# Kernel tuning notes

Hardware: AMD Instinct MI355X
Metric: run time of the kernel (lower is better)

## Reference

```python
import jax, jax.numpy as jnp
from jax import lax


D_MODEL = 1024
BATCH = 8
SEQ = 2048
DEPTH = 2
DEC_BATCH = 128
DEC_SEQ = 1

CHUNK = 128
A_WIDTH = D_MODEL
A_HEADS = 8
A_HEAD_DIM = A_WIDTH // A_HEADS
B_WIDTH = D_MODEL
CONV_W = 3
FFN_HIDDEN = ((8 * D_MODEL // 3 + 255) // 256) * 256
EPS = 1e-6
IN_COLS = 2 * A_WIDTH + 3 * B_WIDTH + 2 * D_MODEL
SPLITS = (A_WIDTH, 2 * A_WIDTH, 2 * A_WIDTH + B_WIDTH, 2 * A_WIDTH + 2 * B_WIDTH,
          2 * A_WIDTH + 3 * B_WIDTH, 2 * A_WIDTH + 3 * B_WIDTH + D_MODEL)


def rms_norm(x, g):
    xf = x.astype(jnp.float32)
    y = xf * lax.rsqrt(jnp.mean(xf * xf, axis=-1, keepdims=True) + EPS)
    return (y * g.astype(jnp.float32)).astype(x.dtype)


def layer_norm(x, g, b):
    xf = x.astype(jnp.float32)
    mu = jnp.mean(xf, axis=-1, keepdims=True)
    xc = xf - mu
    y = xc * lax.rsqrt(jnp.mean(xc * xc, axis=-1, keepdims=True) + EPS)
    return (y * g.astype(jnp.float32) + b.astype(jnp.float32)).astype(x.dtype)


def chunk_spatial_mix(v, w_s, b_s):
    nb, t, _ = v.shape
    n = -(-t // CHUNK)
    pad = n * CHUNK - t
    vp = jnp.pad(v, ((0, 0), (0, pad), (0, 0))).reshape(nb, n, CHUNK, A_HEADS, A_HEAD_DIM)
    causal = jnp.tril(jnp.ones((CHUNK, CHUNK), dtype=bool))
    ws = jnp.where(causal[None], w_s, jnp.zeros((), w_s.dtype))
    mixed = jnp.einsum("hij,bnjhd->bnihd", ws, vp) + b_s.T[:, :, None]
    return mixed.reshape(nb, n * CHUNK, A_WIDTH)[:, :t]


def short_conv(xp, w):
    t = xp.shape[1] - (CONV_W - 1)
    out = xp[:, 0:t] * w[0]
    for k in range(1, CONV_W):
        out = out + xp[:, k:k + t] * w[k]
    return out


def hybrid_mixer(xn, conv_hist, w_in, sgu_ln_g, sgu_ln_b, w_s, b_s, conv_w, w_a_out, w_b_out, w_o):
    z = jnp.einsum("btd,dc->btc", xn, w_in)
    u, v, b_gate, c_gate, x_in, r_a, r_b = jnp.split(z, SPLITS, axis=-1)
    u = jax.nn.gelu(u)
    v = layer_norm(jax.nn.gelu(v), sgu_ln_g, sgu_ln_b)
    y_a = jnp.einsum("btc,cd->btd", u * chunk_spatial_mix(v, w_s, b_s), w_a_out)
    c_in = c_gate * x_in
    xp = jnp.concatenate([conv_hist.astype(c_in.dtype), c_in], axis=1)
    y_b = jnp.einsum("btc,cd->btd", b_gate * short_conv(xp, conv_w), w_b_out)
    h = jax.nn.sigmoid(r_a) * y_a + jax.nn.sigmoid(r_b) * y_b
    out = jnp.einsum("btd,de->bte", h, w_o)
    return out, xp[:, -(CONV_W - 1):], v


def swiglu(x, w_gate, w_up, w_down):
    g = jnp.einsum("btd,df->btf", x, w_gate)
    up = jnp.einsum("btd,df->btf", x, w_up)
    return jnp.einsum("btf,fd->btd", jax.nn.silu(g) * up, w_down)


def decoder_layer(x, conv_hist, mix_pre_g, mix_post_g, w_in, sgu_ln_g, sgu_ln_b, w_s, b_s, conv_w,
                  w_a_out, w_b_out, w_o, ffn_pre_g, ffn_post_g, w_gate, w_up, w_down):
    h, new_hist, v = hybrid_mixer(rms_norm(x, mix_pre_g), conv_hist, w_in, sgu_ln_g, sgu_ln_b,
                                  w_s, b_s, conv_w, w_a_out, w_b_out, w_o)
    x = x + rms_norm(h, mix_post_g)
    f = swiglu(rms_norm(x, ffn_pre_g), w_gate, w_up, w_down)
    x = x + rms_norm(f, ffn_post_g)
    return x, new_hist, v


def setup_inputs(seed: int = 0) -> dict:
    key = jax.random.key(seed)
    ks = jax.random.split(key, 24)
    f32 = jnp.float32
    nrm = lambda k, shape, s: (jax.random.normal(k, shape, f32) * s)
    gain = lambda k, shape: (1.0 + 0.05 * jax.random.normal(k, shape, f32))
    return {
        "x_prompt": nrm(ks[0], (BATCH, SEQ, D_MODEL), 1.0),
        "x_sample": nrm(ks[1], (DEC_BATCH, DEC_SEQ, D_MODEL), 1.0),
        "state_conv": nrm(ks[2], (DEPTH, DEC_BATCH, CONV_W - 1, B_WIDTH), 0.5),
        "mix_pre_g": gain(ks[3], (DEPTH, D_MODEL)),
        "mix_post_g": gain(ks[4], (DEPTH, D_MODEL)),
        "w_in": nrm(ks[5], (DEPTH, D_MODEL, IN_COLS), D_MODEL ** -0.5),
        "sgu_ln_g": gain(ks[6], (DEPTH, A_WIDTH)),
        "sgu_ln_b": nrm(ks[7], (DEPTH, A_WIDTH), 0.02),
        "w_s": nrm(ks[8], (DEPTH, A_HEADS, CHUNK, CHUNK), CHUNK ** -0.5),
        "b_s": 1.0 + nrm(ks[9], (DEPTH, A_HEADS, CHUNK), 0.1),
        "conv_w": nrm(ks[10], (DEPTH, CONV_W, B_WIDTH), CONV_W ** -0.5),
        "w_a_out": nrm(ks[11], (DEPTH, A_WIDTH, D_MODEL), A_WIDTH ** -0.5),
        "w_b_out": nrm(ks[12], (DEPTH, B_WIDTH, D_MODEL), B_WIDTH ** -0.5),
        "w_o": nrm(ks[13], (DEPTH, D_MODEL, D_MODEL), D_MODEL ** -0.5),
        "ffn_pre_g": gain(ks[14], (DEPTH, D_MODEL)),
        "ffn_post_g": gain(ks[15], (DEPTH, D_MODEL)),
        "w_gate": nrm(ks[16], (DEPTH, D_MODEL, FFN_HIDDEN), D_MODEL ** -0.5),
        "w_up": nrm(ks[17], (DEPTH, D_MODEL, FFN_HIDDEN), D_MODEL ** -0.5),
        "w_down": nrm(ks[18], (DEPTH, FFN_HIDDEN, D_MODEL), FFN_HIDDEN ** -0.5),
    }


def reference(x_prompt, x_sample, state_conv, mix_pre_g, mix_post_g, w_in, sgu_ln_g, sgu_ln_b, w_s,
              b_s, conv_w, w_a_out, w_b_out, w_o, ffn_pre_g, ffn_post_g, w_gate, w_up, w_down):
    xp_ = x_prompt
    xs_ = x_sample
    conv_prompt, conv_sample, chunk_v_sample = [], [], []
    for l in range(DEPTH):
        params = (mix_pre_g[l], mix_post_g[l], w_in[l], sgu_ln_g[l], sgu_ln_b[l], w_s[l], b_s[l],
                  conv_w[l], w_a_out[l], w_b_out[l], w_o[l], ffn_pre_g[l], ffn_post_g[l],
                  w_gate[l], w_up[l], w_down[l])
        hist0 = jnp.zeros((xp_.shape[0], CONV_W - 1, B_WIDTH), xp_.dtype)
        xp_, hp, _ = decoder_layer(xp_, hist0, *params)
        xs_, hs, vs = decoder_layer(xs_, state_conv[l], *params)
        conv_prompt.append(hp)
        conv_sample.append(hs)
        chunk_v_sample.append(vs)
    new_conv_prompt = jnp.stack(conv_prompt)
    new_conv_sample = jnp.stack(conv_sample)
    new_chunk_v_sample = jnp.stack(chunk_v_sample)
    return (xp_, xs_, new_conv_prompt, new_conv_sample, new_chunk_v_sample)
```

## Files before the change

### kernel.hip

```cpp
#include <hip/hip_runtime.h>
#include <cstdio>
#include <cstdint>

#define LAS __attribute__((address_space(3)))
#define GAS __attribute__((address_space(1)))
typedef unsigned short bf16_t;
typedef short bf16x8 __attribute__((ext_vector_type(8)));
typedef float f32x4 __attribute__((ext_vector_type(4)));
typedef float f32x2 __attribute__((ext_vector_type(2)));
typedef unsigned u32x4 __attribute__((ext_vector_type(4)));
typedef unsigned u32x2 __attribute__((ext_vector_type(2)));

constexpr int D = 1024, NPROMPT = 16384, NSAMP = 128, SEQ = 2048, NB = 8;
constexpr int M = NPROMPT + NSAMP;
constexpr int MP = 16640;
constexpr int INC = 7168, FF = 2816, NGU = 2 * FF;
constexpr int NA1 = 5120, NA2 = 2048;
constexpr float EPS = 1e-6f;
constexpr int NWAVES = 8;

constexpr size_t O_Y = 0, O_CP = (size_t)M * D, O_CS = O_CP + 2 * NB * 2 * D, O_V = O_CS + 2 * NSAMP * 2 * D, O_END = O_V + 2 * NSAMP * D;

constexpr size_t MiB = 1u << 20;
constexpr size_t WS_CTL = 0, CTL_ZERO_BYTES = 1 * MiB;
constexpr size_t WS_STATS = 1 * MiB;
constexpr size_t WS_W = 4 * MiB;
constexpr size_t W_IN = 0, W_AB = 14 * MiB, W_O = 18 * MiB, W_GU = 20 * MiB, W_DN = 31 * MiB, W_LAYER = 36 * MiB + MiB / 2;
constexpr size_t SLOT = (size_t)MP * D * 2;
constexpr size_t WS_S0 = WS_W + 2 * W_LAYER, WS_END = WS_S0 + 5 * SLOT;
constexpr int CW_BAR = 4096;

__device__ __forceinline__ unsigned cvt_pk_bf16(float lo, float hi) { unsigned r; asm volatile("v_cvt_pk_bf16_f32 %0, %1, %2" : "=v"(r) : "v"(lo), "v"(hi)); return r; }
__device__ __forceinline__ float bf_lo(unsigned w) { return __uint_as_float(w << 16); }
__device__ __forceinline__ float bf_hi(unsigned w) { return __uint_as_float(w & 0xffff0000u); }
__device__ __forceinline__ float fast_exp(float x) { return __builtin_amdgcn_exp2f(x * 1.44269504089f); }
__device__ __forceinline__ float sigmoidf_(float x) { return __builtin_amdgcn_rcpf(1.0f + fast_exp(-x)); }
__device__ __forceinline__ float gelu_tanh(float x) { const float u = x * (1.5957691216f + 0.0713548163f * x * x); return x * __builtin_amdgcn_rcpf(1.0f + fast_exp(-u)); }
__device__ __forceinline__ float wave_sum(float v) {
#pragma unroll
    for (int o = 1; o < 64; o <<= 1) v += __shfl_xor(v, o);
    return v;
}
#define LDS_WAIT() asm volatile("s_waitcnt lgkmcnt(0)" ::: "memory")
#define VM_WAIT() asm volatile("s_waitcnt vmcnt(0)" ::: "memory")

namespace pg8 {
constexpr int BM = 256, BK = 64, HALF = 128, HTB = HALF * BK * 2, STAGE_BYTES = 8 * HTB, NXCD = 8, WGM = 8;
__host__ __device__ __forceinline__ int lds_byte(int r, int c) { const int st = (r >> 4) * 2 + (c >> 5), rr = r & 15, cc = c & 31, ob = rr * 64 + cc * 2; return st * 1024 + (ob ^ (((ob >> 9) & 1) << 5)); }
__host__ __device__ __forceinline__ void stage_rc(int b, int& R, int& C) { const int st = b / 1024, sb = b % 1024, swz = sb ^ (((sb >> 9) & 1) << 5); R = (st >> 1) * 16 + swz / 64; C = (st & 1) * 32 + (swz % 64) / 2; }
__host__ __device__ __forceinline__ int perm32(int rho) { const int n = rho >> 4, i = rho & 15; return 8 * (i >> 2) + 4 * n + (i & 3); }

struct Unit { int pm, pn, part; };
struct Gemm { const bf16_t* A; const bf16_t* Bt; int lda, ldb, K, part_off; };

struct StaticOrder {
    int nM, nN, nwg, G, c;
    __host__ __device__ void init(int Mrows, int N, int G_, int c_) { nM = Mrows / BM; nN = N / BM; nwg = nM * nN; G = G_; c = c_; }
    __host__ __device__ bool next(int i, Unit& u) const {
        const long L = (long)i * G + c; if (L >= nwg) return false;
        int wgid = (int)L; { const int q = nwg / NXCD, r = nwg % NXCD, xcd = wgid % NXCD, off = wgid / NXCD; wgid = (xcd < r ? xcd * (q + 1) : r * (q + 1) + (xcd - r) * q) + off; }
        const int nig = WGM * nN, gid = wgid / nig, fm = gid * WGM, gsz = (nM - fm) < WGM ? (nM - fm) : WGM;
        u.pm = fm + ((wgid % nig) % gsz); u.pn = (wgid % nig) / gsz; u.part = 0; return true;
    }
};
struct PairOrder {
    StaticOrder S;
    __host__ __device__ bool next(int i, Unit& u) const { if (!S.next(i >> 1, u)) return false; u.part = i & 1; return true; }
};

typedef f32x4 Acc[2][2][4][2];

template <class Epi, class Sched>
__device__ __forceinline__ void gemm_phase(LAS unsigned char* lds, const Gemm g, const Sched& S, const Epi& E) {
    int tid_ = threadIdx.x; asm volatile("" : "+v"(tid_));
    const int tid = tid_, wid = __builtin_amdgcn_readfirstlane(tid >> 6), lane = tid & 63, wr = wid >> 2, wc = wid & 3, fr = lane & 15, fq = lane >> 4;
    const int K = g.K, nt = K / BK;
    unsigned voffA[2], voffB[2];
#pragma unroll
    for (int i = 0; i < 2; ++i) { int R, C; stage_rc(tid * 16 + i * 8192, R, C); const int Rb = (R & ~31) + perm32(R & 31);
        voffA[i] = (unsigned)(R * g.lda + C) * 2u; voffB[i] = (unsigned)(Rb * g.ldb + C) * 2u; }
    const size_t kstep = (size_t)(BK * 2);
    const size_t hstepA = (size_t)HALF * g.lda * 2, hstepB = (size_t)HALF * g.ldb * 2;
// ... 82 lines not shown

struct EpiPlain {
    bf16_t* O; int ldc;
    __device__ __forceinline__ void operator()(Acc& acc, const Unit& u, int wr, int wc, int fr, int fq) const {
        const int row0 = u.pm * BM + wr * 64 + fr, col0 = u.pn * BM + wc * 32 + 8 * fq;
#pragma unroll
        for (int ai = 0; ai < 2; ++ai)
#pragma unroll
            for (int m = 0; m < 4; ++m) { bf16_t* rowp = O + (size_t)(row0 + ai * HALF + m * 16) * ldc + col0;
#pragma unroll
                for (int bj = 0; bj < 2; ++bj) *(u32x4*)(rowp + bj * HALF) = pack8(acc[ai][bj][m][0], acc[ai][bj][m][1]); }
    }
};

struct EpiA1 {
    bf16_t* UB; bf16_t* GV; bf16_t* CIN; float* STATS; float* out_cp; float* out_cs;
    __device__ __forceinline__ void operator()(Acc& acc, const Unit& u, int wr, int wc, int fr, int fq) const {
        const int row0 = u.pm * BM + wr * 64 + fr, t = u.pn, cl = wc * 32 + 8 * fq;
        if (t < 4 || (t >= 8 && t < 12)) {
            const bool isu = t < 4; const int col0 = (isu ? t * 256 : 1024 + (t - 8) * 256) + cl;
#pragma unroll
            for (int ai = 0; ai < 2; ++ai)
#pragma unroll
                for (int m = 0; m < 4; ++m) { bf16_t* rowp = UB + (size_t)(row0 + ai * HALF + m * 16) * 2048 + col0;
#pragma unroll
                    for (int bj = 0; bj < 2; ++bj) { f32x4 v0 = acc[ai][bj][m][0], v1 = acc[ai][bj][m][1];
                        if (isu) {
#pragma unroll
                            for (int e = 0; e < 4; ++e) { v0[e] = gelu_tanh(v0[e]); v1[e] = gelu_tanh(v1[e]); } }
                        *(u32x4*)(rowp + bj * HALF) = pack8(v0, v1); } }
        } else if (t < 8) {
// ... 5 lines not shown
#pragma unroll
                    for (int bj = 0; bj < 2; ++bj) { f32x4 v0 = acc[ai][bj][m][0], v1 = acc[ai][bj][m][1];
#pragma unroll
                        for (int e = 0; e < 4; ++e) { v0[e] = gelu_tanh(v0[e]); v1[e] = gelu_tanh(v1[e]); s += v0[e] + v1[e]; q += v0[e] * v0[e] + v1[e] * v1[e]; }
                        *(u32x4*)(rowp + bj * HALF) = pack8(v0, v1); }
                    s += __shfl_xor(s, 16); s += __shfl_xor(s, 32); q += __shfl_xor(q, 16); q += __shfl_xor(q, 32);
                    if (fq == 0) *(f32x2*)(STATS + (size_t)row * 32 + ((t - 4) * 4 + wc) * 2) = (f32x2){s, q}; }
        } else {
            const int col0 = (t - 12) * 128 + cl;
#pragma unroll
            for (int ai = 0; ai < 2; ++ai)
#pragma unroll
                for (int m = 0; m < 4; ++m) { const int row = row0 + ai * HALF + m * 16;
                    const f32x4 p0 = acc[ai][0][m][0] * acc[ai][1][m][0], p1 = acc[ai][0][m][1] * acc[ai][1][m][1];
                    *(u32x4*)(CIN + (size_t)row * D + col0) = pack8(p0, p1);
                    if (row < NPROMPT) { const int tp = row & (SEQ - 1);
                        if (tp >= SEQ - 2) { float* o = out_cp + ((size_t)(row >> 11) * 2 + (tp - (SEQ - 2))) * D + col0; *(f32x4*)o = p0; *(f32x4*)(o + 4) = p1; } }
                    else if (row < M) { float* o = out_cs + ((size_t)(row - NPROMPT) * 2 + 1) * D + col0; *(f32x4*)o = p0; *(f32x4*)(o + 4) = p1; } }
        }
    }
};
struct EpiA2 {
    bf16_t* RATIO; bf16_t* SB;
    __device__ __forceinline__ void operator()(Acc& acc, const Unit& u, int wr, int wc, int fr, int fq) const {
        const int row0 = u.pm * BM + wr * 64 + fr, col0 = u.pn * 128 + wc * 32 + 8 * fq;
#pragma unroll
        for (int ai = 0; ai < 2; ++ai)
#pragma unroll
            for (int m = 0; m < 4; ++m) { const size_t off = (size_t)(row0 + ai * HALF + m * 16) * D + col0; f32x4 rt[2], sb[2];
#pragma unroll
                for (int n = 0; n < 2; ++n)
#pragma unroll
                    for (int e = 0; e < 4; ++e) { const float ea = 1.0f + fast_exp(-acc[ai][0][m][n][e]), eb = 1.0f + fast_exp(-acc[ai][1][m][n][e]); const float ra = __builtin_amdgcn_rcpf(ea);
// ... 85 lines not shown
            else XB_SPIN(xb_ld(&bar[XB_TOPGEN]) == tg, bar);
            __builtin_amdgcn_fence(__ATOMIC_ACQUIRE, "agent");
            xb_add(&bar[XB_XGEN(b.x)], 1u);
            asm volatile("s_waitcnt vmcnt(0)" ::: "memory");
        } else {
            XB_SPIN(xb_ld(&bar[XB_XGEN(b.x)]) == gen, bar);
            __builtin_amdgcn_fence(__ATOMIC_ACQUIRE, "agent");
            asm volatile("s_waitcnt vmcnt(0)" ::: "memory");
        }
    }
    __syncthreads();
}

constexpr int RING_BYTES = 131072, LDSCTL_OFF = RING_BYTES, MISC_OFF = LDSCTL_OFF + 320, LDS_BYTES = 147456;
struct Args { const float* in[19]; float* out; unsigned char* ws; };
struct Frame { LAS unsigned char* lds; int tid, lane, wave, G, bid; };
#define CAS __attribute__((address_space(4)))
typedef const CAS unsigned char* kptr_t;
__device__ __forceinline__ kptr_t kargs() { kptr_t p = (kptr_t)__builtin_amdgcn_kernarg_segment_ptr(); asm volatile("" : "+s"(p)); return p; }
__device__ __forceinline__ const float* inp(int i) { return *(const float* const CAS*)(kargs() + 8 * i); }
__device__ __forceinline__ float* outp() { return *(float* const CAS*)(kargs() + 8 * 19); }
__device__ __forceinline__ unsigned char* wsp() { return *(unsigned char* const CAS*)(kargs() + 8 * 20); }

__device__ __forceinline__ void transpose_item(const float* W, int N, int k0, int scol0, bf16_t* WT, int drow0, int ldk, int koff, LAS float* scr, int lane) {
#pragma unroll 8
    for (int i = 0; i < 32; ++i) { const int kk = 2 * i + (lane >> 5); scr[kk * 33 + (lane & 31)] = W[(size_t)(k0 + kk) * N + scol0 + (lane & 31)]; }
    LDS_WAIT(); asm volatile("" ::: "memory");
    const int c = lane & 7;
#pragma unroll
    for (int j = 0; j < 4; ++j) { const int n = (lane >> 3) + 8 * j; const LAS float* s = scr + (8 * c) * 33 + n;
        u32x4 o; o.x = cvt_pk_bf16(s[0 * 33], s[1 * 33]); o.y = cvt_pk_bf16(s[2 * 33], s[3 * 33]); o.z = cvt_pk_bf16(s[4 * 33], s[5 * 33]); o.w = cvt_pk_bf16(s[6 * 33], s[7 * 33]);
        *(u32x4*)(WT + (size_t)(drow0 + n) * ldk + koff + k0 + 8 * c) = o; }
    LDS_WAIT(); asm volatile("" ::: "memory");
}
__device__ __forceinline__ int win_src(int p) {
    const int t = p >> 8, r = p & 255;
    if (t < 12) return p;
    if (t < 20) { const int j = t - 12; return r < 128 ? 3072 + 128 * j + r : 4096 + 128 * j + (r - 128); }
    const int j = t - 20; return r < 128 ? 5120 + 128 * j + r : 6144 + 128 * j + (r - 128);
}
__device__ __forceinline__ void p0_weights(Frame& F) {
    LAS float* scr = (LAS float*)(F.lds + F.wave * 16384);
    const int gw = F.bid * NWAVES + F.wave, NGW = F.G * NWAVES;
    constexpr int I_IN = 16 * (INC / 32), I_SQ = 16 * (D / 32), I_GU = 16 * (NGU / 32), I_DN = (FF / 64) * (D / 32);
    constexpr int PER_LAYER = I_IN + 3 * I_SQ + I_GU + I_DN;
    for (int it = gw; it < 2 * PER_LAYER; it += NGW) {
        const int l = it / PER_LAYER; int r = it % PER_LAYER;
        unsigned char* wl = wsp() + WS_W + (size_t)l * W_LAYER;
        if (r < I_IN) { const int nb = r % (INC / 32), kb = r / (INC / 32); transpose_item(inp(5) + (size_t)l * D * INC, INC, 64 * kb, win_src(32 * nb), (bf16_t*)(wl + W_IN), 32 * nb, D, 0, scr, F.lane); continue; } r -= I_IN;
        if (r < I_SQ) { const int nb = r % 32, kb = r / 32; transpose_item(inp(11) + (size_t)l * D * D, D, 64 * kb, 32 * nb, (bf16_t*)(wl + W_AB), 32 * nb, 2048, 0, scr, F.lane); continue; } r -= I_SQ;
        if (r < I_SQ) { const int nb = r % 32, kb = r / 32; transpose_item(inp(12) + (size_t)l * D * D, D, 64 * kb, 32 * nb, (bf16_t*)(wl + W_AB), 32 * nb, 2048, 1024, scr, F.lane); continue; } r -= I_SQ;
        if (r < I_SQ) { const int nb = r % 32, kb = r / 32; transpose_item(inp(13) + (size_t)l * D * D, D, 64 * kb, 32 * nb, (bf16_t*)(wl + W_O), 32 * nb, D, 0, scr, F.lane); continue; } r -= I_SQ;
        if (r < I_GU) { const int nb = r % (NGU / 32), kb = r / (NGU / 32); const int p = 32 * nb, j = p >> 8, rr = p & 255;
            const float* W = (rr < 128 ? inp(16) : inp(17)) + (size_t)l * D * FF; const int sc = 128 * j + (rr & 127);
            transpose_item(W, FF, 64 * kb, sc, (bf16_t*)(wl + W_GU), p, D, 0, scr, F.lane); continue; } r -= I_GU;
        { const int nb = r % 32, kb = r / 32; transpose_item(inp(18) + (size_t)l * FF * D, D, 64 * kb, 32 * nb, (bf16_t*)(wl + W_DN), 32 * nb, FF, 0, scr, F.lane); }
    }
}

__device__ __forceinline__ void norm_phase(Frame& F, const bf16_t* src, const float* g_res, const float* xin_prompt, const float* xin_sample, float* xout, const float* g_next, bf16_t* xn) {
    int tid_ = threadIdx.x; asm volatile("" : "+v"(tid_));
    const int lane = tid_ & 63, wave = __builtin_amdgcn_readfirstlane(tid_ >> 6);
    const int gw = F.bid * NWAVES + wave, NGW = F.G * NWAVES;
    f32x4 gr[4], gn[4];
#pragma unroll
    for (int j = 0; j < 4; ++j) { gr[j] = g_res ? *(const f32x4*)(g_res + 4 * lane + 256 * j) : (f32x4){0.f, 0.f, 0.f, 0.f}; gn[j] = g_next ? *(const f32x4*)(g_next + 4 * lane + 256 * j) : (f32x4){0.f, 0.f, 0.f, 0.f}; }
    for (int row = gw; row < MP; row += NGW) {
        if (row >= M) { if (xn) {
#pragma unroll
                for (int j = 0; j < 4; ++j) *(u32x2*)(xn + (size_t)row * D + 4 * lane + 256 * j) = (u32x2){0u, 0u}; }
            continue; }
        const float* xr = row < NPROMPT ? xin_prompt + (size_t)row * D : xin_sample + (size_t)(row - NPROMPT) * D;
        f32x4 x[4];
#pragma unroll
        for (int j = 0; j < 4; ++j) x[j] = *(const f32x4*)(xr + 4 * lane + 256 * j);
        if (src) {
            f32x4 o[4]; float ss = 0.f;
#pragma unroll
            for (int j = 0; j < 4; ++j) { const u32x2 w = *(const u32x2*)(src + (size_t)row * D + 4 * lane + 256 * j); o[j] = (f32x4){bf_lo(w.x), bf_hi(w.x), bf_lo(w.y), bf_hi(w.y)};
                ss += (o[j][0] * o[j][0] + o[j][1] * o[j][1]) + (o[j][2] * o[j][2] + o[j][3] * o[j][3]); }
            const float rs = 1.0f / sqrtf(wave_sum(ss) * (1.0f / D) + EPS);
#pragma unroll
            for (int j = 0; j < 4; ++j) x[j] = x[j] + o[j] * rs * gr[j];
        }
        if (xout) {
#pragma unroll
// ... 15 lines not shown
    int tid_ = threadIdx.x; asm volatile("" : "+v"(tid_));
    const int tid = tid_, lane = tid & 63, wave = __builtin_amdgcn_readfirstlane(tid >> 6), h = F.bid & 7;
    bf16_t* UB = (bf16_t*)(wsp() + WS_S0); const bf16_t* GV = (const bf16_t*)(wsp() + WS_S0 + 2 * SLOT); const bf16_t* CIN = (const bf16_t*)(wsp() + WS_S0 + 3 * SLOT);
    const float* STATS = (const float*)(wsp() + WS_STATS);
    LAS bf16_t* WSl = (LAS bf16_t*)(F.lds + MX_WS); LAS bf16_t* VT = (LAS bf16_t*)(F.lds + MX_VT); LAS f32x2* ST = (LAS f32x2*)(F.lds + MX_ST);
    const float* Ws = inp(8) + ((size_t)l * 8 + h) * 128 * 128;
    for (int idx = tid; idx < 128 * 32; idx += NWAVES * 64) { const int i = idx >> 5, j4 = (idx & 31) * 4; const f32x4 w = *(const f32x4*)(Ws + i * 128 + j4);
        const float a = j4 + 0 <= i ? w[0] : 0.f, b = j4 + 1 <= i ? w[1] : 0.f, c = j4 + 2 <= i ? w[2] : 0.f, d = j4 + 3 <= i ? w[3] : 0.f;
        *(LAS u32x2*)(WSl + i * MP_PITCH + j4) = (u32x2){cvt_pk_bf16(a, b), cvt_pk_bf16(c, d)}; }
    const int d8 = tid & 15, cb = 128 * h + 8 * d8;
    float lg[8], lb[8], cw0[8], cw1[8], cw2[8];
#pragma unroll
    for (int e = 0; e < 8; ++e) { lg[e] = inp(6)[l * D + cb + e]; lb[e] = inp(7)[l * D + cb + e]; cw0[e] = inp(10)[(l * 3 + 0) * D + cb + e]; cw1[e] = inp(10)[(l * 3 + 1) * D + cb + e]; cw2[e] = inp(10)[(l * 3 + 2) * D + cb + e]; }
    const float ws00 = Ws[0], bs0 = inp(9)[((size_t)l * 8 + h) * 128];
    const int nchunk = NPROMPT / 128;
    for (int c = F.bid >> 3; c <= nchunk; c += F.G >> 3) {
        const bool samp = c == nchunk; if (samp && (F.bid >> 3) != 0) break;
        const int r0 = c * 128;
#pragma unroll
        for (int q = 0; q < 4; ++q) { const int j = (tid >> 4) + 32 * q, row = r0 + j;
            u32x4 o = {0u, 0u, 0u, 0u};
            if (row < M) {
                const u32x4 c2 = *(const u32x4*)(CIN + (size_t)row * D + cb); const u32x4 bg = *(const u32x4*)(UB + (size_t)row * 2048 + 1024 + cb);
                float x1[8], x0[8];
                if (!samp) { const int tp = row & (SEQ - 1); u32x4 c1 = {0u, 0u, 0u, 0u}, c0 = {0u, 0u, 0u, 0u};
                    if (tp >= 1) c1 = *(const u32x4*)(CIN + (size_t)(row - 1) * D + cb);
                    if (tp >= 2) c0 = *(const u32x4*)(CIN + (size_t)(row - 2) * D + cb);
                    x1[0] = bf_lo(c1.x); x1[1] = bf_hi(c1.x); x1[2] = bf_lo(c1.y); x1[3] = bf_hi(c1.y); x1[4] = bf_lo(c1.z); x1[5] = bf_hi(c1.z); x1[6] = bf_lo(c1.w); x1[7] = bf_hi(c1.w);
                    x0[0] = bf_lo(c0.x); x0[1] = bf_hi(c0.x); x0[2] = bf_lo(c0.y); x0[3] = bf_hi(c0.y); x0[4] = bf_lo(c0.z); x0[5] = bf_hi(c0.z); x0[6] = bf_lo(c0.w); x0[7] = bf_hi(c0.w);
                } else { const float* hs = inp(2) + (((size_t)l * NSAMP + (row - NPROMPT)) * 2) * D + cb; float* oc = outp() + O_CS + (((size_t)l * NSAMP + (row - NPROMPT)) * 2) * D + cb;
#pragma unroll
                    for (int e = 0; e < 8; ++e) { x0[e] = hs[e]; x1[e] = hs[D + e]; oc[e] = x1[e]; } }
                const float x2[8] = {bf_lo(c2.x), bf_hi(c2.x), bf_lo(c2.y), bf_hi(c2.y), bf_lo(c2.z), bf_hi(c2.z), bf_lo(c2.w), bf_hi(c2.w)};
                const float bgf[8] = {bf_lo(bg.x), bf_hi(bg.x), bf_lo(bg.y), bf_hi(bg.y), bf_lo(bg.z), bf_hi(bg.z), bf_lo(bg.w), bf_hi(bg.w)};
                float r[8];
#pragma unroll
                for (int e = 0; e < 8; ++e) r[e] = bgf[e] * (cw0[e] * x0[e] + cw1[e] * x1[e] + cw2[e] * x2[e]);
                o.x = cvt_pk_bf16(r[0], r[1]); o.y = cvt_pk_bf16(r[2], r[3]); o.z = cvt_pk_bf16(r[4], r[5]); o.w = cvt_pk_bf16(r[6], r[7]);
            }
            *(u32x4*)(UB + (size_t)row * 2048 + 1024 + cb) = o; }
        if (tid < 128) { const float* sp = STATS + (size_t)(r0 + tid) * 32; float s = 0.f, q = 0.f;
#pragma unroll
            for (int k = 0; k < 8; ++k) { const f32x4 p = *(const f32x4*)(sp + 4 * k); s += p[0] + p[2]; q += p[1] + p[3]; }
            const float mean = s * (1.0f / D), var = q * (1.0f / D) - mean * mean; ST[tid] = (f32x2){mean, 1.0f / sqrtf(var + EPS)}; }
        LDS_WAIT(); __syncthreads();
        if (!samp) {
#pragma unroll
            for (int q = 0; q < 4; ++q) { const int j = (tid >> 4) + 32 * q; const u32x4 g = *(const u32x4*)(GV + (size_t)(r0 + j) * D + cb); const f32x2 st = ST[j];
                const float xv[8] = {bf_lo(g.x), bf_hi(g.x), bf_lo(g.y), bf_hi(g.y), bf_lo(g.z), bf_hi(g.z), bf_lo(g.w), bf_hi(g.w)};
#pragma unroll
                for (int e = 0; e < 8; e += 2) { const float y0 = (xv[e] - st.x) * st.y * lg[e] + lb[e], y1 = (xv[e + 1] - st.x) * st.y * lg[e + 1] + lb[e + 1]; const unsigned w = cvt_pk_bf16(y0, y1);
                    VT[(8 * d8 + e) * MP_PITCH + j] = (bf16_t)(w & 0xffffu); VT[(8 * d8 + e + 1) * MP_PITCH + j] = (bf16_t)(w >> 16); } }
            LDS_WAIT(); __syncthreads();
            const int i0 = 16 * wave, fr = lane & 15, fq = lane >> 4; f32x4 acc[8];
#pragma unroll
            for (int db = 0; db < 8; ++db) acc[db] = (f32x4){0.f, 0.f, 0.f, 0.f};
            for (int k0 = 0; k0 <= i0 + 15; k0 += 32) { const bf16x8 wf = *(const LAS bf16x8*)(WSl + (i0 + fr) * MP_PITCH + k0 + 8 * fq);
#pragma unroll
// ... 9 lines not shown
                if (row < M) { const u32x4 g = *(const u32x4*)(GV + (size_t)row * D + cb); const u32x4 uw = *(const u32x4*)(UB + (size_t)row * 2048 + cb); const f32x2 st = ST[j];
                    const float xv[8] = {bf_lo(g.x), bf_hi(g.x), bf_lo(g.y), bf_hi(g.y), bf_lo(g.z), bf_hi(g.z), bf_lo(g.w), bf_hi(g.w)};
                    const float uf[8] = {bf_lo(uw.x), bf_hi(uw.x), bf_lo(uw.y), bf_hi(uw.y), bf_lo(uw.z), bf_hi(uw.z), bf_lo(uw.w), bf_hi(uw.w)};
                    float* ov = outp() + O_V + ((size_t)l * NSAMP + (row - NPROMPT)) * D + cb; float r[8];
#pragma unroll
                    for (int e = 0; e < 8; ++e) { const float y = (xv[e] - st.x) * st.y * lg[e] + lb[e]; ov[e] = y; r[e] = uf[e] * (ws00 * y + bs0); }
                    o.x = cvt_pk_bf16(r[0], r[1]); o.y = cvt_pk_bf16(r[2], r[3]); o.z = cvt_pk_bf16(r[4], r[5]); o.w = cvt_pk_bf16(r[6], r[7]); }
                *(u32x4*)(UB + (size_t)row * 2048 + cb) = o; }
        }
        __syncthreads();
    }
}

#define SLOTP(i) ((bf16_t*)(wsp() + WS_S0 + (size_t)(i) * SLOT))
#define WLP(l, off) ((const bf16_t*)(wsp() + WS_W + (size_t)(l) * W_LAYER + (off)))
__global__ void __launch_bounds__(NWAVES * 64, 2) fwd_kernel(Args args) {
    extern __shared__ __attribute__((aligned(16))) unsigned char lds_raw[];
    Frame F;
    F.lds = (LAS unsigned char*)lds_raw;
    F.tid = threadIdx.x; F.lane = F.tid & 63; F.wave = __builtin_amdgcn_readfirstlane(F.tid >> 6);
    F.G = gridDim.x; F.bid = blockIdx.x;
    volatile LAS unsigned* MISC = (volatile LAS unsigned*)(F.lds + MISC_OFF);
    for (int u = F.tid; u < (LDS_BYTES - LDSCTL_OFF) / 4; u += NWAVES * 64) ((LAS unsigned*)(F.lds + LDSCTL_OFF))[u] = 0u;
    __syncthreads();
    XcdBarrier bar = xcd_barrier_post((unsigned*)(wsp() + WS_CTL) + CW_BAR, MISC + 8);
#define GRID_BAR() xcd_barrier(bar)

    p0_weights(F);
    norm_phase(F, nullptr, nullptr, inp(0), inp(1), nullptr, inp(3), SLOTP(4));
    GRID_BAR();

    for (int l = 0; l < 2; ++l) {
        {
            pg8::Gemm g{SLOTP(4), WLP(l, W_IN), D, D, D, 0}; pg8::StaticOrder S; S.init(MP, NA1, F.G, F.bid);
            pg8::EpiA1 E{SLOTP(0), SLOTP(2), SLOTP(3), (float*)(wsp() + WS_STATS), outp() + O_CP + (size_t)l * NB * 2 * D, outp() + O_CS + (size_t)l * NSAMP * 2 * D};
            pg8::gemm_phase(F.lds, g, S, E);
        }
        GRID_BAR();
        mix_phase(F, l);
        GRID_BAR();
        {
            pg8::Gemm g{SLOTP(4), WLP(l, W_IN) + (size_t)NA1 * D, D, D, D, 0}; pg8::StaticOrder S; S.init(MP, NA2, F.G, F.bid);
            pg8::EpiA2 E{SLOTP(2), SLOTP(3)};
            pg8::gemm_phase(F.lds, g, S, E);
        }
        GRID_BAR();
        {
            pg8::Gemm g{SLOTP(0), WLP(l, W_AB), 2048, 2048, D, D}; pg8::PairOrder S; S.S.init(MP, D, F.G, F.bid);
            pg8::EpiB E{SLOTP(2), SLOTP(3), SLOTP(4)};
            pg8::gemm_phase(F.lds, g, S, E);
        }
        GRID_BAR();
        {
            pg8::Gemm g{SLOTP(4), WLP(l, W_O), D, D, D, 0}; pg8::StaticOrder S; S.init(MP, D, F.G, F.bid);
            pg8::EpiPlain E{SLOTP(2), D};
            pg8::gemm_phase(F.lds, g, S, E);
        }
        GRID_BAR();
        {   float* Y = outp() + O_Y;
            norm_phase(F, SLOTP(2), inp(4) + l * D, l == 0 ? inp(0) : Y, l == 0 ? inp(1) : Y + (size_t)NPROMPT * D, Y, inp(14) + l * D, SLOTP(0)); }
        GRID_BAR();
        {
            pg8::Gemm g{SLOTP(0), WLP(l, W_GU), D, D, D, 0}; pg8::StaticOrder S; S.init(MP, NGU, F.G, F.bid);
            pg8::EpiD E{SLOTP(2)};
            pg8::gemm_phase(F.lds, g, S, E);
        }
        GRID_BAR();
        {
            pg8::Gemm g{SLOTP(2), WLP(l, W_DN), FF, FF, FF, 0}; pg8::StaticOrder S; S.init(MP, D, F.G, F.bid);
            pg8::EpiPlain E{SLOTP(1), D};
            pg8::gemm_phase(F.lds, g, S, E);
        }
        GRID_BAR();
        {   float* Y = outp() + O_Y;
            norm_phase(F, SLOTP(1), inp(15) + l * D, Y, Y + (size_t)NPROMPT * D, Y, l == 0 ? inp(3) + D : nullptr, l == 0 ? SLOTP(4) : nullptr); }
        if (l == 0) GRID_BAR();
    }
}

extern "C" void kernel_launch(void* const* d_in, const int* in_sizes, int n_in, void* d_out, int out_size, void* d_ws, size_t ws_size, hipStream_t stream) {
    static int grid = 0;
    if (grid == 0) {
        if (n_in != 19 || in_sizes[0] != NPROMPT * D || (size_t)out_size != O_END || ws_size < WS_END) {
            fprintf(stderr, "kernel_launch: shape mismatch: n_in %d in0 %d out %d ws %zu (need %zu)\n", n_in, n_in > 0 ? in_sizes[0] : -1, out_size, ws_size, (size_t)WS_END); grid = -1; return; }
        int dev = 0, cus = 0, per_cu = 0;
        if (hipGetDevice(&dev) != hipSuccess || hipDeviceGetAttribute(&cus, hipDeviceAttributeMultiprocessorCount, dev) != hipSuccess) { grid = -1; return; }
        if (hipFuncSetAttribute((const void*)fwd_kernel, hipFuncAttributeMaxDynamicSharedMemorySize, LDS_BYTES) != hipSuccess) { fprintf(stderr, "kernel_launch: hipFuncSetAttribute failed\n"); grid = -1; return; }
        if (hipOccupancyMaxActiveBlocksPerMultiprocessor(&per_cu, (const void*)fwd_kernel, NWAVES * 64, LDS_BYTES) != hipSuccess || per_cu < 1)
            fprintf(stderr, "kernel_launch: occupancy query reports %d workgroups per CU\n", per_cu);
        (void)hipGetLastError();
        grid = cus;
        if (grid % 8 != 0) fprintf(stderr, "kernel_launch: grid %d not a multiple of 8\n", grid);
    }
    if (grid < 0) return;
    (void)hipMemsetAsync((char*)d_ws + WS_CTL, 0, CTL_ZERO_BYTES, stream);
    Args a{};
    for (int i = 0; i < 19; ++i) a.in[i] = (const float*)d_in[i];
    a.out = (float*)d_out; a.ws = (unsigned char*)d_ws;
    hipLaunchKernelGGL(fwd_kernel, dim3(grid), dim3(NWAVES * 64), LDS_BYTES, stream, a);
}
```

Before: 1.755 ms.

## Handle decode sample rows with dedicated skinny GEMM strips instead of padded tiles

The 128 sample rows previously rode along in the big 256-row tiled GEMMs as a padded 65th M-tile (MP=16640). They are now computed by a separate strip-GEMM path (sgemm_strip) that splits K across waves and reduces through LDS. Each strip runs before the matching prompt GEMM phase, and the prompt GEMMs shrink to 64 M-tiles with compile-time tile counts. The grid is fixed at 256 workgroups and the kernel refuses to launch on fewer CUs. The intent is to drop the wasted padded-tile work and the load imbalance of the extra tile row. The cost is extra small-GEMM phases with LDS reductions, separate sample LayerNorm statistics, and less flexibility in grid size.

```diff
diff --git a/kernel.hip b/kernel.hip
--- a/kernel.hip
+++ b/kernel.hip
@@ -24,6 +24,7 @@
 constexpr size_t MiB = 1u << 20;
 constexpr size_t WS_CTL = 0, CTL_ZERO_BYTES = 1 * MiB;
 constexpr size_t WS_STATS = 1 * MiB;
+constexpr size_t WS_SSTATS = 3 * MiB + MiB / 2;
 constexpr size_t WS_W = 4 * MiB;
 constexpr size_t W_IN = 0, W_AB = 14 * MiB, W_O = 18 * MiB, W_GU = 20 * MiB, W_DN = 31 * MiB, W_LAYER = 36 * MiB + MiB / 2;
 constexpr size_t SLOT = (size_t)MP * D * 2;
@@ -53,19 +54,21 @@
 struct Unit { int pm, pn, part; };
 struct Gemm { const bf16_t* A; const bf16_t* Bt; int lda, ldb, K, part_off; };
 
-struct StaticOrder {
-    int nM, nN, nwg, G, c;
-    __host__ __device__ void init(int Mrows, int N, int G_, int c_) { nM = Mrows / BM; nN = N / BM; nwg = nM * nN; G = G_; c = c_; }
-    __host__ __device__ bool next(int i, Unit& u) const {
-        const long L = (long)i * G + c; if (L >= nwg) return false;
-        int wgid = (int)L; { const int q = nwg / NXCD, r = nwg % NXCD, xcd = wgid % NXCD, off = wgid / NXCD; wgid = (xcd < r ? xcd * (q + 1) : r * (q + 1) + (xcd - r) * q) + off; }
-        const int nig = WGM * nN, gid = wgid / nig, fm = gid * WGM, gsz = (nM - fm) < WGM ? (nM - fm) : WGM;
+constexpr int GRID = 256;
+template <int NM, int NN> struct StaticOrder {
+    int c;
+    __device__ __forceinline__ void init(int c_) { c = c_; }
+    __device__ __forceinline__ bool next(int i, Unit& u) const {
+        constexpr int nwg = NM * NN, q = nwg / NXCD, r = nwg % NXCD, nig = WGM * NN;
+        const int L = i * GRID + c; if (L >= nwg) return false;
+        int wgid = L; { const int xcd = wgid % NXCD, off = wgid / NXCD; wgid = (xcd < r ? xcd * (q + 1) : r * (q + 1) + (xcd - r) * q) + off; }
+        const int gid = wgid / nig, fm = gid * WGM, gsz = (NM - fm) < WGM ? (NM - fm) : WGM;
         u.pm = fm + ((wgid % nig) % gsz); u.pn = (wgid % nig) / gsz; u.part = 0; return true;
     }
 };
-struct PairOrder {
-    StaticOrder S;
-    __host__ __device__ bool next(int i, Unit& u) const { if (!S.next(i >> 1, u)) return false; u.part = i & 1; return true; }
+template <int NM, int NN> struct PairOrder {
+    StaticOrder<NM, NN> S;
+    __device__ __forceinline__ bool next(int i, Unit& u) const { if (!S.next(i >> 1, u)) return false; u.part = i & 1; return true; }
 };
 
 typedef f32x4 Acc[2][2][4][2];
@@ -178,7 +181,7 @@
 };
 
 struct EpiA1 {
-    bf16_t* UB; bf16_t* GV; bf16_t* CIN; float* STATS; float* out_cp; float* out_cs;
+    bf16_t* UB; bf16_t* GV; bf16_t* CIN; float* STATS; float* out_cp;
     __device__ __forceinline__ void operator()(Acc& acc, const Unit& u, int wr, int wc, int fr, int fq) const {
         const int row0 = u.pm * BM + wr * 64 + fr, t = u.pn, cl = wc * 32 + 8 * fq;
         if (t < 4 || (t >= 8 && t < 12)) {
@@ -214,9 +217,8 @@
                 for (int m = 0; m < 4; ++m) { const int row = row0 + ai * HALF + m * 16;
                     const f32x4 p0 = acc[ai][0][m][0] * acc[ai][1][m][0], p1 = acc[ai][0][m][1] * acc[ai][1][m][1];
                     *(u32x4*)(CIN + (size_t)row * D + col0) = pack8(p0, p1);
-                    if (row < NPROMPT) { const int tp = row & (SEQ - 1);
-                        if (tp >= SEQ - 2) { float* o = out_cp + ((size_t)(row >> 11) * 2 + (tp - (SEQ - 2))) * D + col0; *(f32x4*)o = p0; *(f32x4*)(o + 4) = p1; } }
-                    else if (row < M) { float* o = out_cs + ((size_t)(row - NPROMPT) * 2 + 1) * D + col0; *(f32x4*)o = p0; *(f32x4*)(o + 4) = p1; } }
+                    const int tp = row & (SEQ - 1);
+                    if (tp >= SEQ - 2) { float* o = out_cp + ((size_t)(row >> 11) * 2 + (tp - (SEQ - 2))) * D + col0; *(f32x4*)o = p0; *(f32x4*)(o + 4) = p1; } }
         }
     }
 };
@@ -332,7 +334,7 @@
 
 constexpr int RING_BYTES = 131072, LDSCTL_OFF = RING_BYTES, MISC_OFF = LDSCTL_OFF + 320, LDS_BYTES = 147456;
 struct Args { const float* in[19]; float* out; unsigned char* ws; };
-struct Frame { LAS unsigned char* lds; int tid, lane, wave, G, bid; };
+struct Frame { LAS unsigned char* lds; int tid, lane, wave, bid; };
 #define CAS __attribute__((address_space(4)))
 typedef const CAS unsigned char* kptr_t;
 __device__ __forceinline__ kptr_t kargs() { kptr_t p = (kptr_t)__builtin_amdgcn_kernarg_segment_ptr(); asm volatile("" : "+s"(p)); return p; }
@@ -359,7 +361,7 @@
 }
 __device__ __forceinline__ void p0_weights(Frame& F) {
     LAS float* scr = (LAS float*)(F.lds + F.wave * 16384);
-    const int gw = F.bid * NWAVES + F.wave, NGW = F.G * NWAVES;
+    const int gw = F.bid * NWAVES + F.wave, NGW = pg8::GRID * NWAVES;
     constexpr int I_IN = 16 * (INC / 32), I_SQ = 16 * (D / 32), I_GU = 16 * (NGU / 32), I_DN = (FF / 64) * (D / 32);
     constexpr int PER_LAYER = I_IN + 3 * I_SQ + I_GU + I_DN;
     for (int it = gw; it < 2 * PER_LAYER; it += NGW) {
@@ -379,15 +381,11 @@
 __device__ __forceinline__ void norm_phase(Frame& F, const bf16_t* src, const float* g_res, const float* xin_prompt, const float* xin_sample, float* xout, const float* g_next, bf16_t* xn) {
     int tid_ = threadIdx.x; asm volatile("" : "+v"(tid_));
     const int lane = tid_ & 63, wave = __builtin_amdgcn_readfirstlane(tid_ >> 6);
-    const int gw = F.bid * NWAVES + wave, NGW = F.G * NWAVES;
+    const int gw = F.bid * NWAVES + wave, NGW = pg8::GRID * NWAVES;
     f32x4 gr[4], gn[4];
 #pragma unroll
     for (int j = 0; j < 4; ++j) { gr[j] = g_res ? *(const f32x4*)(g_res + 4 * lane + 256 * j) : (f32x4){0.f, 0.f, 0.f, 0.f}; gn[j] = g_next ? *(const f32x4*)(g_next + 4 * lane + 256 * j) : (f32x4){0.f, 0.f, 0.f, 0.f}; }
-    for (int row = gw; row < MP; row += NGW) {
-        if (row >= M) { if (xn) {
-#pragma unroll
-                for (int j = 0; j < 4; ++j) *(u32x2*)(xn + (size_t)row * D + 4 * lane + 256 * j) = (u32x2){0u, 0u}; }
-            continue; }
+    for (int row = gw; row < M; row += NGW) {
         const float* xr = row < NPROMPT ? xin_prompt + (size_t)row * D : xin_sample + (size_t)(row - NPROMPT) * D;
         f32x4 x[4];
 #pragma unroll
@@ -433,7 +431,7 @@
     for (int e = 0; e < 8; ++e) { lg[e] = inp(6)[l * D + cb + e]; lb[e] = inp(7)[l * D + cb + e]; cw0[e] = inp(10)[(l * 3 + 0) * D + cb + e]; cw1[e] = inp(10)[(l * 3 + 1) * D + cb + e]; cw2[e] = inp(10)[(l * 3 + 2) * D + cb + e]; }
     const float ws00 = Ws[0], bs0 = inp(9)[((size_t)l * 8 + h) * 128];
     const int nchunk = NPROMPT / 128;
-    for (int c = F.bid >> 3; c <= nchunk; c += F.G >> 3) {
+    for (int c = F.bid >> 3; c <= nchunk; c += pg8::GRID >> 3) {
         const bool samp = c == nchunk; if (samp && (F.bid >> 3) != 0) break;
         const int r0 = c * 128;
 #pragma unroll
@@ -458,9 +456,9 @@
                 o.x = cvt_pk_bf16(r[0], r[1]); o.y = cvt_pk_bf16(r[2], r[3]); o.z = cvt_pk_bf16(r[4], r[5]); o.w = cvt_pk_bf16(r[6], r[7]);
             }
             *(u32x4*)(UB + (size_t)row * 2048 + 1024 + cb) = o; }
-        if (tid < 128) { const float* sp = STATS + (size_t)(r0 + tid) * 32; float s = 0.f, q = 0.f;
-#pragma unroll
-            for (int k = 0; k < 8; ++k) { const f32x4 p = *(const f32x4*)(sp + 4 * k); s += p[0] + p[2]; q += p[1] + p[3]; }
+        if (tid < 128) { const float* sp = samp ? (const float*)(wsp() + WS_SSTATS) + (size_t)tid * 64 : STATS + (size_t)(r0 + tid) * 32; float s = 0.f, q = 0.f;
+            const int np = samp ? 16 : 8;
+            for (int k = 0; k < np; ++k) { const f32x4 p = *(const f32x4*)(sp + 4 * k); s += p[0] + p[2]; q += p[1] + p[3]; }
             const float mean = s * (1.0f / D), var = q * (1.0f / D) - mean * mean; ST[tid] = (f32x2){mean, 1.0f / sqrtf(var + EPS)}; }
         LDS_WAIT(); __syncthreads();
         if (!samp) {
@@ -500,12 +498,124 @@
 
 #define SLOTP(i) ((bf16_t*)(wsp() + WS_S0 + (size_t)(i) * SLOT))
 #define WLP(l, off) ((const bf16_t*)(wsp() + WS_W + (size_t)(l) * W_LAYER + (off)))
+
+constexpr int SP_PITCH = 36;
+__device__ __forceinline__ void sgemm_strip(LAS unsigned char* lds, const bf16_t* A, int lda, const bf16_t* W, int ldb, int p0, int p1, int K, f32x4& v0, f32x4& v1) {
+    int tid_ = threadIdx.x; asm volatile("" : "+v"(tid_));
+    const int tid = tid_, wave = __builtin_amdgcn_readfirstlane(tid >> 6), lane = tid & 63, fr = lane & 15, fq = lane >> 4;
+    const int kper = K >> 3, nsteps = kper >> 5;
+    const bf16_t* ap = A + (size_t)fr * lda + wave * kper + 8 * fq;
+    const bf16_t* bp0 = W + (size_t)(p0 + fr) * ldb + wave * kper + 8 * fq;
+    const bf16_t* bp1 = W + (size_t)(p1 + fr) * ldb + wave * kper + 8 * fq;
+    f32x4 acc[8][2];
+#pragma unroll
+    for (int m = 0; m < 8; ++m) { acc[m][0] = (f32x4){0.f, 0.f, 0.f, 0.f}; acc[m][1] = (f32x4){0.f, 0.f, 0.f, 0.f}; }
+    bf16x8 ac[8], bc[2], an[8], bn[2];
+#pragma unroll
+    for (int m = 0; m < 8; ++m) ac[m] = *(const bf16x8*)(ap + (size_t)(16 * m) * lda);
+    bc[0] = *(const bf16x8*)bp0; bc[1] = *(const bf16x8*)bp1;
+    for (int s = 0; s < nsteps; ++s) {
+        if (s + 1 < nsteps) {
+#pragma unroll
+            for (int m = 0; m < 8; ++m) an[m] = *(const bf16x8*)(ap + (size_t)(16 * m) * lda + 32 * (s + 1));
+            bn[0] = *(const bf16x8*)(bp0 + 32 * (s + 1)); bn[1] = *(const bf16x8*)(bp1 + 32 * (s + 1));
+        }
+#pragma unroll
+        for (int m = 0; m < 8; ++m) { acc[m][0] = __builtin_amdgcn_mfma_f32_16x16x32_bf16(bc[0], ac[m], acc[m][0], 0, 0, 0); acc[m][1] = __builtin_amdgcn_mfma_f32_16x16x32_bf16(bc[1], ac[m], acc[m][1], 0, 0, 0); }
+#pragma unroll
+        for (int m = 0; m < 8; ++m) ac[m] = an[m];
+        bc[0] = bn[0]; bc[1] = bn[1];
+    }
+    LAS float* P = (LAS float*)lds;
+    if (wave >= 4) { LAS float* Pw = P + (wave - 4) * 128 * SP_PITCH;
+#pragma unroll
+        for (int m = 0; m < 8; ++m)
+#pragma unroll
+            for (int n = 0; n < 2; ++n) *(LAS f32x4*)(Pw + (16 * m + fr) * SP_PITCH + 16 * n + 4 * fq) = acc[m][n]; }
+    LDS_WAIT(); __syncthreads();
+    if (wave < 4) { LAS float* Pw = P + wave * 128 * SP_PITCH;
+#pragma unroll
+        for (int m = 0; m < 8; ++m)
+#pragma unroll
+            for (int n = 0; n < 2; ++n) { LAS f32x4* p = (LAS f32x4*)(Pw + (16 * m + fr) * SP_PITCH + 16 * n + 4 * fq); const f32x4 t = *p + acc[m][n]; *p = t; } }
+    LDS_WAIT(); __syncthreads();
+    const int row = tid >> 2, q = tid & 3;
+    v0 = (f32x4){0.f, 0.f, 0.f, 0.f}; v1 = v0;
+#pragma unroll
+    for (int w = 0; w < 4; ++w) { v0 += *(const LAS f32x4*)(P + w * 128 * SP_PITCH + row * SP_PITCH + 4 * q); v1 += *(const LAS f32x4*)(P + w * 128 * SP_PITCH + row * SP_PITCH + 16 + 4 * q); }
+    LDS_WAIT(); __syncthreads();
+}
+__device__ __forceinline__ u32x2 pack4(const f32x4 v) { return (u32x2){cvt_pk_bf16(v[0], v[1]), cvt_pk_bf16(v[2], v[3])}; }
+__device__ __forceinline__ f32x4 unpack4(const u32x2 w) { return (f32x4){bf_lo(w.x), bf_hi(w.x), bf_lo(w.y), bf_hi(w.y)}; }
+
+template <int PH> __device__ __forceinline__ void sample_phase(Frame& F, int l) {
+    const int tid = threadIdx.x, row = tid >> 2, q = tid & 3; const size_t grow = (size_t)NPROMPT + row;
+    constexpr int NSTRIP = PH == 0 ? 160 : PH == 1 ? 64 : PH == 4 ? 176 : 32;
+    int first = F.bid, stride = pg8::GRID;
+    if (PH == 4) { if (F.bid < 128) return; first = F.bid - 128; stride = pg8::GRID - 128; }
+    for (int idx = first; idx < NSTRIP; idx += stride) {
+        f32x4 v0, v1;
+        if (PH == 0) {
+            int p0, p1; if (idx < 96) { p0 = 32 * idx; p1 = p0 + 16; } else { const int i = idx - 96; p0 = 256 * (12 + (i >> 3)) + 16 * (i & 7); p1 = p0 + 128; }
+            sgemm_strip(F.lds, SLOTP(4) + (size_t)NPROMPT * D, D, WLP(l, W_IN), D, p0, p1, D, v0, v1);
+            const int t = p0 >> 8;
+            if (t < 4) {
+#pragma unroll
+                for (int e = 0; e < 4; ++e) { v0[e] = gelu_tanh(v0[e]); v1[e] = gelu_tanh(v1[e]); }
+                bf16_t* o = SLOTP(0) + grow * 2048 + 4 * q; *(u32x2*)(o + p0) = pack4(v0); *(u32x2*)(o + p1) = pack4(v1);
+            } else if (t < 8) {
+                float s = 0.f, qq = 0.f;
+#pragma unroll
+                for (int e = 0; e < 4; ++e) { v0[e] = gelu_tanh(v0[e]); v1[e] = gelu_tanh(v1[e]); s += v0[e] + v1[e]; qq += v0[e] * v0[e] + v1[e] * v1[e]; }
+                bf16_t* o = SLOTP(2) + grow * D + 4 * q - 1024; *(u32x2*)(o + p0) = pack4(v0); *(u32x2*)(o + p1) = pack4(v1);
+                s += __shfl_xor(s, 1); s += __shfl_xor(s, 2); qq += __shfl_xor(qq, 1); qq += __shfl_xor(qq, 2);
+                if (q == 0) *(f32x2*)((float*)(wsp() + WS_SSTATS) + row * 64 + ((p0 - 1024) >> 5) * 2) = (f32x2){s, qq};
+            } else if (t < 12) {
+                bf16_t* o = SLOTP(0) + grow * 2048 + 1024 + 4 * q - 2048; *(u32x2*)(o + p0) = pack4(v0); *(u32x2*)(o + p1) = pack4(v1);
+            } else {
+                const int col = 128 * (t - 12) + (p0 & 127) + 4 * q; const f32x4 c = v0 * v1;
+                *(u32x2*)(SLOTP(3) + grow * D + col) = pack4(c);
+                *(f32x4*)(outp() + O_CS + (((size_t)l * NSAMP + row) * 2 + 1) * D + col) = c;
+            }
+        } else if (PH == 1) {
+            const int t = 20 + (idx >> 3), p0 = 256 * t + 16 * (idx & 7), p1 = p0 + 128;
+            sgemm_strip(F.lds, SLOTP(4) + (size_t)NPROMPT * D, D, WLP(l, W_IN), D, p0, p1, D, v0, v1);
+            const int col = 128 * (t - 20) + (p0 & 127) + 4 * q; f32x4 rt, sb;
+#pragma unroll
+            for (int e = 0; e < 4; ++e) { const float ea = 1.0f + fast_exp(-v0[e]), eb = 1.0f + fast_exp(-v1[e]); sb[e] = __builtin_amdgcn_rcpf(eb); rt[e] = eb * __builtin_amdgcn_rcpf(ea); }
+            *(u32x2*)(SLOTP(2) + grow * D + col) = pack4(rt); *(u32x2*)(SLOTP(3) + grow * D + col) = pack4(sb);
+        } else if (PH == 2) {
+            const int p0 = 32 * idx, p1 = p0 + 16; f32x4 y0, y1;
+            sgemm_strip(F.lds, SLOTP(0) + (size_t)NPROMPT * 2048, 2048, WLP(l, W_AB), 2048, p0, p1, D, y0, y1);
+            sgemm_strip(F.lds, SLOTP(0) + (size_t)NPROMPT * 2048 + D, 2048, WLP(l, W_AB) + D, 2048, p0, p1, D, v0, v1);
+            const bf16_t* rp = SLOTP(2) + grow * D + 4 * q; const bf16_t* sp = SLOTP(3) + grow * D + 4 * q; bf16_t* hp = SLOTP(4) + grow * D + 4 * q;
+            const f32x4 h0 = unpack4(*(const u32x2*)(sp + p0)) * (unpack4(*(const u32x2*)(rp + p0)) * y0 + v0), h1 = unpack4(*(const u32x2*)(sp + p1)) * (unpack4(*(const u32x2*)(rp + p1)) * y1 + v1);
+            *(u32x2*)(hp + p0) = pack4(h0); *(u32x2*)(hp + p1) = pack4(h1);
+        } else if (PH == 3) {
+            const int p0 = 32 * idx, p1 = p0 + 16;
+            sgemm_strip(F.lds, SLOTP(4) + (size_t)NPROMPT * D, D, WLP(l, W_O), D, p0, p1, D, v0, v1);
+            bf16_t* o = SLOTP(2) + grow * D + 4 * q; *(u32x2*)(o + p0) = pack4(v0); *(u32x2*)(o + p1) = pack4(v1);
+        } else if (PH == 4) {
+            const int t = idx >> 3, p0 = 256 * t + 16 * (idx & 7), p1 = p0 + 128;
+            sgemm_strip(F.lds, SLOTP(0) + (size_t)NPROMPT * D, D, WLP(l, W_GU), D, p0, p1, D, v0, v1);
+            f32x4 a;
+#pragma unroll
+            for (int e = 0; e < 4; ++e) a[e] = v0[e] * sigmoidf_(v0[e]) * v1[e];
+            *(u32x2*)(SLOTP(2) + grow * FF + 128 * t + (p0 & 127) + 4 * q) = pack4(a);
+        } else {
+            const int p0 = 32 * idx, p1 = p0 + 16;
+            sgemm_strip(F.lds, SLOTP(2) + (size_t)NPROMPT * FF, FF, WLP(l, W_DN), FF, p0, p1, FF, v0, v1);
+            bf16_t* o = SLOTP(1) + grow * D + 4 * q; *(u32x2*)(o + p0) = pack4(v0); *(u32x2*)(o + p1) = pack4(v1);
+        }
+    }
+}
+
 __global__ void __launch_bounds__(NWAVES * 64, 2) fwd_kernel(Args args) {
     extern __shared__ __attribute__((aligned(16))) unsigned char lds_raw[];
     Frame F;
     F.lds = (LAS unsigned char*)lds_raw;
     F.tid = threadIdx.x; F.lane = F.tid & 63; F.wave = __builtin_amdgcn_readfirstlane(F.tid >> 6);
-    F.G = gridDim.x; F.bid = blockIdx.x;
+    F.bid = blockIdx.x;
     volatile LAS unsigned* MISC = (volatile LAS unsigned*)(F.lds + MISC_OFF);
     for (int u = F.tid; u < (LDS_BYTES - LDSCTL_OFF) / 4; u += NWAVES * 64) ((LAS unsigned*)(F.lds + LDSCTL_OFF))[u] = 0u;
     __syncthreads();
@@ -517,28 +627,32 @@
     GRID_BAR();
 
     for (int l = 0; l < 2; ++l) {
+        sample_phase<0>(F, l);
         {
-            pg8::Gemm g{SLOTP(4), WLP(l, W_IN), D, D, D, 0}; pg8::StaticOrder S; S.init(MP, NA1, F.G, F.bid);
-            pg8::EpiA1 E{SLOTP(0), SLOTP(2), SLOTP(3), (float*)(wsp() + WS_STATS), outp() + O_CP + (size_t)l * NB * 2 * D, outp() + O_CS + (size_t)l * NSAMP * 2 * D};
+            pg8::Gemm g{SLOTP(4), WLP(l, W_IN), D, D, D, 0}; pg8::StaticOrder<64, NA1 / 256> S; S.init(F.bid);
+            pg8::EpiA1 E{SLOTP(0), SLOTP(2), SLOTP(3), (float*)(wsp() + WS_STATS), outp() + O_CP + (size_t)l * NB * 2 * D};
             pg8::gemm_phase(F.lds, g, S, E);
         }
         GRID_BAR();
         mix_phase(F, l);
         GRID_BAR();
+        sample_phase<1>(F, l);
         {
-            pg8::Gemm g{SLOTP(4), WLP(l, W_IN) + (size_t)NA1 * D, D, D, D, 0}; pg8::StaticOrder S; S.init(MP, NA2, F.G, F.bid);
+            pg8::Gemm g{SLOTP(4), WLP(l, W_IN) + (size_t)NA1 * D, D, D, D, 0}; pg8::StaticOrder<64, NA2 / 256> S; S.init(F.bid);
             pg8::EpiA2 E{SLOTP(2), SLOTP(3)};
             pg8::gemm_phase(F.lds, g, S, E);
         }
         GRID_BAR();
+        sample_phase<2>(F, l);
         {
-            pg8::Gemm g{SLOTP(0), WLP(l, W_AB), 2048, 2048, D, D}; pg8::PairOrder S; S.S.init(MP, D, F.G, F.bid);
+            pg8::Gemm g{SLOTP(0), WLP(l, W_AB), 2048, 2048, D, D}; pg8::PairOrder<64, 4> S; S.S.init(F.bid);
             pg8::EpiB E{SLOTP(2), SLOTP(3), SLOTP(4)};
             pg8::gemm_phase(F.lds, g, S, E);
         }
         GRID_BAR();
+        sample_phase<3>(F, l);
         {
-            pg8::Gemm g{SLOTP(4), WLP(l, W_O), D, D, D, 0}; pg8::StaticOrder S; S.init(MP, D, F.G, F.bid);
+            pg8::Gemm g{SLOTP(4), WLP(l, W_O), D, D, D, 0}; pg8::StaticOrder<64, 4> S; S.init(F.bid);
             pg8::EpiPlain E{SLOTP(2), D};
             pg8::gemm_phase(F.lds, g, S, E);
         }
@@ -546,14 +660,16 @@
         {   float* Y = outp() + O_Y;
             norm_phase(F, SLOTP(2), inp(4) + l * D, l == 0 ? inp(0) : Y, l == 0 ? inp(1) : Y + (size_t)NPROMPT * D, Y, inp(14) + l * D, SLOTP(0)); }
         GRID_BAR();
+        sample_phase<4>(F, l);
         {
-            pg8::Gemm g{SLOTP(0), WLP(l, W_GU), D, D, D, 0}; pg8::StaticOrder S; S.init(MP, NGU, F.G, F.bid);
+            pg8::Gemm g{SLOTP(0), WLP(l, W_GU), D, D, D, 0}; pg8::StaticOrder<64, NGU / 256> S; S.init(F.bid);
             pg8::EpiD E{SLOTP(2)};
             pg8::gemm_phase(F.lds, g, S, E);
         }
         GRID_BAR();
+        sample_phase<5>(F, l);
         {
-            pg8::Gemm g{SLOTP(2), WLP(l, W_DN), FF, FF, FF, 0}; pg8::StaticOrder S; S.init(MP, D, F.G, F.bid);
+            pg8::Gemm g{SLOTP(2), WLP(l, W_DN), FF, FF, FF, 0}; pg8::StaticOrder<64, 4> S; S.init(F.bid);
             pg8::EpiPlain E{SLOTP(1), D};
             pg8::gemm_phase(F.lds, g, S, E);
         }
@@ -575,8 +691,8 @@
         if (hipOccupancyMaxActiveBlocksPerMultiprocessor(&per_cu, (const void*)fwd_kernel, NWAVES * 64, LDS_BYTES) != hipSuccess || per_cu < 1)
             fprintf(stderr, "kernel_launch: occupancy query reports %d workgroups per CU\n", per_cu);
         (void)hipGetLastError();
-        grid = cus;
-        if (grid % 8 != 0) fprintf(stderr, "kernel_launch: grid %d not a multiple of 8\n", grid);
+        if (cus < pg8::GRID) { fprintf(stderr, "kernel_launch: %d CUs, need %d\n", cus, pg8::GRID); grid = -1; return; }
+        grid = pg8::GRID;
     }
     if (grid < 0) return;
     (void)hipMemsetAsync((char*)d_ws + WS_CTL, 0, CTL_ZERO_BYTES, stream);
```

Measured after the change: 1.639 ms. -6.6%, faster.
